# Performance work log

Hardware: AMD Instinct MI355X
Metric: run time of the kernel (lower is better)

The kernel has to match this reference:

```python
import jax, jax.numpy as jnp
from jax import lax
import numpy as np

D_MODEL = 1024
BATCH = 32
SEQ = 2048
DEPTH = 4

N_MIXERS = 3
HEAD_DIM = 64
N_HEADS = D_MODEL // HEAD_DIM
MIX_WIDTH = N_HEADS * HEAD_DIM
Q_BLOCK = 128
ROPE_THETA = 10000.0
NEG_INF = -1e30
PLE_DIM = 256
MAX_POS_OFFSET = 4096
DEEPNORM_ALPHA = (2 * DEPTH) ** 0.25
DEEPNORM_BETA = (8 * DEPTH) ** -0.25
LN_EPS = 1e-5
RMS_EPS = 1e-6

SWA_WINDOW = 128
SWA_KV_HEADS = 4
SWA_GROUP = N_HEADS // SWA_KV_HEADS
SWA_KV = SWA_KV_HEADS * HEAD_DIM
SWA_IN = MIX_WIDTH + 2 * SWA_KV + MIX_WIDTH

MLA_Q_LORA = 384
MLA_KV_LORA = 256
MLA_NOPE = 64
MLA_ROPE = 32
MLA_V = 64
MLA_IN = MLA_Q_LORA + MLA_KV_LORA + MLA_ROPE + MIX_WIDTH

NSA_KV_GROUPS = 4
NSA_GROUP = N_HEADS // NSA_KV_GROUPS
NSA_KV = NSA_KV_GROUPS * HEAD_DIM
CMP_BLOCK = 32
CMP_STRIDE = 16
SEL_BLOCK = 64
N_SEL = 8
SEL_Q_BLOCK = 32
SEL_FORCE = 1e9
NSA_WINDOW = 512
PHI_HIDDEN = 256
NSA_IN = MIX_WIDTH + 6 * NSA_KV + 3 * N_HEADS + MIX_WIDTH


def _layernorm(x, g, b):
    xf = x.astype(jnp.float32)
    mu = xf.mean(-1, keepdims=True)
    var = jnp.square(xf - mu).mean(-1, keepdims=True)
    return ((xf - mu) * lax.rsqrt(var + LN_EPS) * g + b).astype(x.dtype)


def _rmsnorm(x, g):
    xf = x.astype(jnp.float32)
    return (xf * lax.rsqrt(jnp.mean(xf * xf, -1, keepdims=True) + RMS_EPS) * g).astype(x.dtype)


def _rope(x, pos):
    half = x.shape[-1] // 2
    inv = ROPE_THETA ** (-jnp.arange(half, dtype=jnp.float32) / half)
    ang = pos.astype(jnp.float32)[..., None] * inv
    cos = jnp.cos(ang)[:, :, None, :]
    sin = jnp.sin(ang)[:, :, None, :]
    x1 = x[..., :half].astype(jnp.float32)
    x2 = x[..., half:].astype(jnp.float32)
    return jnp.concatenate([x1 * cos - x2 * sin, x2 * cos + x1 * sin], -1).astype(x.dtype)


def _banded_gqa(q, k, v, window, sinks):
    B, S, G, R, D = q.shape
    nb = S // Q_BLOCK
    n_prev = -(-(window - 1) // Q_BLOCK)
    span = (n_prev + 1) * Q_BLOCK
    pad = n_prev * Q_BLOCK
    kp = jnp.pad(k, ((0, 0), (pad, 0), (0, 0), (0, 0)))
    vp = jnp.pad(v, ((0, 0), (pad, 0), (0, 0), (0, 0)))
    qb = q.reshape(B, nb, Q_BLOCK, G, R, D).transpose(1, 0, 2, 3, 4, 5)
    scale = D ** -0.5

    def blk(args):
        b, qblk = args
        start = b * Q_BLOCK
        kb = lax.dynamic_slice_in_dim(kp, start, span, axis=1)
        vb = lax.dynamic_slice_in_dim(vp, start, span, axis=1)
        t = start + jnp.arange(Q_BLOCK)
        j = start - pad + jnp.arange(span)
        mask = (j[None, :] <= t[:, None]) & (j[None, :] > t[:, None] - window) & (j[None, :] >= 0)
        s = jnp.einsum('bqgrd,bkgd->bgrqk', qblk, kb).astype(jnp.float32) * scale
        s = jnp.where(mask, s, NEG_INF)
        if sinks is None:
            pr = jax.nn.softmax(s, axis=-1)
        else:
            snk = jnp.broadcast_to(sinks.astype(jnp.float32).reshape(1, G, R, 1, 1), s.shape[:-1] + (1,))
            pr = jax.nn.softmax(jnp.concatenate([s, snk], -1), axis=-1)[..., :-1]
        return jnp.einsum('bgrqk,bkgd->bqgrd', pr.astype(vb.dtype), vb)

    ob = lax.map(blk, (jnp.arange(nb), qb))
    return ob.transpose(1, 0, 2, 3, 4, 5).reshape(B, S, G, R, D)


def _mla_attention(q_nope, q_rope, k_nope, k_rope, v):
    B, S, H, Dn = q_nope.shape
    Dr = q_rope.shape[-1]
    nb = S // Q_BLOCK
    scale = (Dn + Dr) ** -0.5
    qn = q_nope.reshape(B, nb, Q_BLOCK, H, Dn).transpose(1, 0, 2, 3, 4)
    qr = q_rope.reshape(B, nb, Q_BLOCK, H, Dr).transpose(1, 0, 2, 3, 4)
    kpos = jnp.arange(S)

    def blk(args):
        b, qnb, qrb = args
        t = b * Q_BLOCK + jnp.arange(Q_BLOCK)
        s = (jnp.einsum('bqhd,bkhd->bhqk', qnb, k_nope)
             + jnp.einsum('bqhd,bkd->bhqk', qrb, k_rope)).astype(jnp.float32) * scale
        pr = jax.nn.softmax(jnp.where(kpos[None, :] <= t[:, None], s, NEG_INF), axis=-1)
        return jnp.einsum('bhqk,bkhd->bqhd', pr.astype(v.dtype), v)

    ob = lax.map(blk, (jnp.arange(nb), qn, qr))
    return ob.transpose(1, 0, 2, 3, 4).reshape(B, S, H, v.shape[-1])


def _selected_attention(q, k, v, sel):
    B, S, G, R, D = q.shape
    K = sel.shape[-1]
    n_blk = S // SEL_BLOCK
    nq = S // SEL_Q_BLOCK
    scale = D ** -0.5
    kb = k.reshape(B, n_blk, SEL_BLOCK, G, D).transpose(0, 3, 1, 2, 4)
    vb = v.reshape(B, n_blk, SEL_BLOCK, G, D).transpose(0, 3, 1, 2, 4)
    qb = q.reshape(B, nq, SEL_Q_BLOCK, G, R, D).transpose(1, 0, 2, 3, 4, 5)
    ib = sel.reshape(B, G, nq, SEL_Q_BLOCK, K).transpose(2, 0, 1, 3, 4)
    gather = jax.vmap(jax.vmap(lambda blocks, ids: blocks[ids]))
    offs = jnp.arange(SEL_BLOCK)

    def blk(args):
        b, qblk, iblk = args
        t = b * SEL_Q_BLOCK + jnp.arange(SEL_Q_BLOCK)
        kg = gather(kb, iblk).reshape(B, G, SEL_Q_BLOCK, K * SEL_BLOCK, D)
        vg = gather(vb, iblk).reshape(B, G, SEL_Q_BLOCK, K * SEL_BLOCK, D)
        kpos = (iblk[..., None] * SEL_BLOCK + offs).reshape(B, G, SEL_Q_BLOCK, K * SEL_BLOCK)
        mask = (kpos <= t[None, None, :, None])[:, :, None]
        s = jnp.einsum('bqgrd,bgqkd->bgrqk', qblk, kg).astype(jnp.float32) * scale
        pr = jax.nn.softmax(jnp.where(mask, s, NEG_INF), axis=-1)
        return jnp.einsum('bgrqk,bgqkd->bqgrd', pr.astype(vg.dtype), vg)

    ob = lax.map(blk, (jnp.arange(nq), qb, ib))
    return ob.transpose(1, 0, 2, 3, 4, 5).reshape(B, S, G, R, D)


def _mixer_swa(h, positions, w_in, sinks):
    B, S, _ = h.shape
    proj = h @ w_in
    q, k, v, z = jnp.split(proj, [MIX_WIDTH, MIX_WIDTH + SWA_KV, MIX_WIDTH + 2 * SWA_KV], axis=-1)
    q = _rope(q.reshape(B, S, N_HEADS, HEAD_DIM), positions).reshape(B, S, SWA_KV_HEADS, SWA_GROUP, HEAD_DIM)
    k = _rope(k.reshape(B, S, SWA_KV_HEADS, HEAD_DIM), positions)
    v = v.reshape(B, S, SWA_KV_HEADS, HEAD_DIM)
    o = _banded_gqa(q, k, v, SWA_WINDOW, sinks).reshape(B, S, MIX_WIDTH)
    return o * jax.nn.silu(z)


def _mixer_mla(h, positions, w_in, q_norm, kv_norm, w_uq, w_ukv):
    B, S, _ = h.shape
    proj = h @ w_in
    cq, ckv, kr, z = jnp.split(proj, [MLA_Q_LORA, MLA_Q_LORA + MLA_KV_LORA,
                                      MLA_Q_LORA + MLA_KV_LORA + MLA_ROPE], axis=-1)
    q = (_rmsnorm(cq, q_norm) @ w_uq).reshape(B, S, N_HEADS, MLA_NOPE + MLA_ROPE)
    q_nope = q[..., :MLA_NOPE]
    q_rope = _rope(q[..., MLA_NOPE:], positions)
    kv = (_rmsnorm(ckv, kv_norm) @ w_ukv).reshape(B, S, N_HEADS, MLA_NOPE + MLA_V)
    k_nope = kv[..., :MLA_NOPE]
    v = kv[..., MLA_NOPE:]
    k_rope = _rope(kr[:, :, None, :], positions)[:, :, 0, :]
    o = _mla_attention(q_nope, q_rope, k_nope, k_rope, v).reshape(B, S, MIX_WIDTH)
    return o * jax.nn.silu(z)


def _mixer_nsa(h, positions, w_in, cmp_pos, phi_k1, phi_k2, phi_v1, phi_v2):
    B, S, _ = h.shape
    G, R, D = NSA_KV_GROUPS, NSA_GROUP, HEAD_DIM
    proj = h @ w_in
    cuts = np.cumsum([MIX_WIDTH] + [NSA_KV] * 6 + [3 * N_HEADS]).tolist()
    q, k_c, v_c, k_s, v_s, k_w, v_w, gl, z = jnp.split(proj, cuts, axis=-1)
    q = _rope(q.reshape(B, S, N_HEADS, D), positions).reshape(B, S, G, R, D)
    scale = D ** -0.5
    t_idx = jnp.arange(S)

    n_cmp = (S - CMP_BLOCK) // CMP_STRIDE + 1
    tok = jnp.arange(n_cmp)[:, None] * CMP_STRIDE + jnp.arange(CMP_BLOCK)[None, :]

    def compress(t, w1, w2):
        blocks = t.reshape(B, S, G, D)[:, tok] + cmp_pos[:, None, :]
        flat = blocks.transpose(0, 1, 3, 2, 4).reshape(B, n_cmp, G, CMP_BLOCK * D)
        return jax.nn.silu(flat @ w1) @ w2

    blk_end = tok[:, -1]
    kc = _rope(compress(k_c, phi_k1, phi_k2), positions[:, blk_end])
    vc = compress(v_c, phi_v1, phi_v2)
    cmask = blk_end[None, :] <= t_idx[:, None]
    sc = jnp.einsum('bsgrd,bngd->bgrsn', q, kc).astype(jnp.float32) * scale
    pc = jnp.where(cmask, jax.nn.softmax(jnp.where(cmask, sc, NEG_INF), axis=-1), 0.0)
    o_cmp = jnp.einsum('bgrsn,bngd->bsgrd', pc.astype(vc.dtype), vc)

    n_blk = S // SEL_BLOCK
    n_top = min(N_SEL, n_blk)
    j = jnp.arange(n_blk)
    cstart = tok[:, 0]
    overlap = ((cstart[:, None] < (j[None, :] + 1) * SEL_BLOCK)
               & (cstart[:, None] + CMP_BLOCK > j[None, :] * SEL_BLOCK)).astype(jnp.float32)
    imp = jnp.einsum('bgrsn,nj->bgsj', pc, overlap)
    cur = (t_idx // SEL_BLOCK)[:, None]
    forced = (j[None, :] == 0) | (j[None, :] == cur) | (j[None, :] == cur - 1)
    score = jnp.where(forced, SEL_FORCE, jnp.where(j[None, :] <= cur, imp, -SEL_FORCE))
    _, sel = lax.top_k(score, n_top)
    ks = _rope(k_s.reshape(B, S, G, D), positions)
    o_slc = _selected_attention(q, ks, v_s.reshape(B, S, G, D), sel)

    kw = _rope(k_w.reshape(B, S, G, D), positions)
    o_win = _banded_gqa(q, kw, v_w.reshape(B, S, G, D), NSA_WINDOW, None)

    g = jax.nn.sigmoid(gl.astype(jnp.float32)).astype(h.dtype).reshape(B, S, 3, G, R, 1)
    o = g[:, :, 0] * o_cmp + g[:, :, 1] * o_slc + g[:, :, 2] * o_win
    return o.reshape(B, S, MIX_WIDTH) * jax.nn.silu(z)


def setup_inputs(seed: int = 0) -> dict:
    key = jax.random.key(seed)
    ks = list(jax.random.split(key, 40))

    def nrm(shape, scale):
        return jax.random.normal(ks.pop(), shape, jnp.float32) * scale

    def gain(shape):
        return 1.0 + nrm(shape, 0.02)

    x = nrm((BATCH, SEQ, D_MODEL), 1.0)
    p = nrm((DEPTH, BATCH, SEQ, PLE_DIM), 1.0)
    positions = (jax.random.randint(ks.pop(), (BATCH, 1), 0, MAX_POS_OFFSET, dtype=jnp.int32)
                 + jnp.arange(SEQ, dtype=jnp.int32)[None, :]).astype(jnp.int32)
    return {
        'x': x,
        'p': p,
        'positions': positions,
        'w_out': nrm((DEPTH, MIX_WIDTH, D_MODEL), MIX_WIDTH ** -0.5 * DEEPNORM_BETA),
        'ln_g': gain((DEPTH, D_MODEL)),
        'ln_b': nrm((DEPTH, D_MODEL), 0.02),
        'pe_gate': nrm((DEPTH, D_MODEL, D_MODEL), D_MODEL ** -0.5),
        'pe_proj': nrm((DEPTH, PLE_DIM, D_MODEL), PLE_DIM ** -0.5),
        'l0_w_in': nrm((D_MODEL, SWA_IN), D_MODEL ** -0.5),
        'l0_sinks': nrm((N_HEADS,), 0.5),
# ... rest of the reference not shown
```

## Files before the change

kernel.hip:

```cpp
#include <hip/hip_runtime.h>
#include <hip/hip_cooperative_groups.h>
#include <stdint.h>
#include <stdio.h>
namespace cg = cooperative_groups;

typedef __attribute__((ext_vector_type(8))) short bf16x8;
typedef __attribute__((ext_vector_type(16))) float f32x16;
typedef __attribute__((ext_vector_type(2))) float f32x2_t;
typedef __attribute__((ext_vector_type(2))) __bf16 bf16x2_t;
typedef unsigned short bf16_t;

#define DI __device__ __forceinline__
#define MFMA(a, b, c) __builtin_amdgcn_mfma_f32_32x32x16_bf16((a), (b), (c), 0, 0, 0)

constexpr int SEQ = 2048;
constexpr int NB = 32;
constexpr int MTOK = NB * SEQ;
constexpr int DM = 1024;
constexpr float LOG2E = 1.4426950408889634f;
constexpr float NEGF = -1e30f;
constexpr float DN_ALPHA = 1.681792830507429f;

constexpr size_t al256(size_t x) { return (x + 255) & ~(size_t)255; }
constexpr size_t OFF_WIN0T = 0;
constexpr size_t OFF_WIN1T = OFF_WIN0T + (size_t)2560 * 1024 * 2;
constexpr size_t OFF_WIN2T = OFF_WIN1T + (size_t)1792 * 1024 * 2;
constexpr size_t OFF_WIN3T = OFF_WIN2T + (size_t)3840 * 1024 * 2;
constexpr size_t OFF_WUQT = OFF_WIN3T + (size_t)2560 * 1024 * 2;
constexpr size_t OFF_WUKVT = OFF_WUQT + (size_t)1536 * 384 * 2;
constexpr size_t OFF_PK1T = OFF_WUKVT + (size_t)2048 * 256 * 2;
constexpr size_t OFF_PV1T = OFF_PK1T + (size_t)256 * 2048 * 2;
constexpr size_t OFF_PK2T = OFF_PV1T + (size_t)256 * 2048 * 2;
constexpr size_t OFF_PV2T = OFF_PK2T + (size_t)256 * 256 * 2;
constexpr size_t OFF_WOUTT = OFF_PV2T + (size_t)256 * 256 * 2;
constexpr size_t OFF_PGT = OFF_WOUTT + (size_t)4 * 1024 * 1024 * 2;
constexpr size_t OFF_PPT = OFF_PGT + (size_t)4 * 1024 * 1024 * 2;
constexpr size_t OFF_C1 = OFF_PPT + (size_t)4 * 1024 * 256 * 2;
constexpr size_t OFF_C2 = OFF_C1 + 4 * 1024 * 4;
constexpr size_t OFF_BIAS = OFF_C2 + 4 * 1024 * 4;
constexpr size_t OFF_CS64 = OFF_BIAS + 2 * 256 * 4;
constexpr size_t OFF_CS32 = OFF_CS64 + (size_t)MTOK * 32 * 8;
constexpr size_t OFF_STATS = OFF_CS32 + (size_t)MTOK * 16 * 8;
constexpr size_t OFF_MSTAT = OFF_STATS + (size_t)MTOK * 32 * 4;
constexpr size_t OFF_XB = OFF_MSTAT + (size_t)MTOK * 16 * 4;
constexpr size_t OFF_BIG = OFF_XB + (size_t)MTOK * 1024 * 2;
constexpr size_t BIG_ELEMS = (size_t)MTOK * 5280;
constexpr size_t OFF_BAR = OFF_BIG + BIG_ELEMS * 2 + 65536;
constexpr size_t OFF_PB = OFF_BAR + 16384;
constexpr size_t WS_NEED = OFF_PB + (size_t)4 * MTOK * 256 * 2;

constexpr size_t MK = MTOK;
constexpr size_t BG_PP = MK * 1024;
constexpr size_t SW_Q = 0, SW_K = MK * 1024, SW_VT = MK * 1280, SW_Z = MK * 1536;
constexpr size_t ML_CQ = 0, ML_CKV = MK * 384, ML_Z = MK * 640, ML_KR = MK * 1664, ML_QN = MK * 1696, ML_QR = MK * 2720,
                 ML_KN = MK * 3232, ML_VT = MK * 4256;
constexpr size_t NS_Q = 0, NS_KCR = MK * 1024, NS_VCR = MK * 1280, NS_KS = MK * 1536, NS_VST = MK * 1792, NS_KW = MK * 2048,
                 NS_VWT = MK * 2304, NS_Z = MK * 2560, NS_GL = MK * 3584, NS_HK = MK * 3648, NS_HV = MK * 3712,
                 NS_KC2 = MK * 3776, NS_VCT = MK * 3792;

constexpr int NTHR = 512;
constexpr int LDS_TILE = 256 * 72;
constexpr int LDS_GEMM_BYTES = 4 * LDS_TILE * 2;
constexpr int LDS_ROW_OFF = LDS_GEMM_BYTES;
constexpr int LDS_VEC_OFF = LDS_GEMM_BYTES + 2048;
constexpr int LDS_BYTES = LDS_GEMM_BYTES + 2048 + 4096;
constexpr int ATT_LDS = 73728;

struct Params {
  const float* x; const float* p; const int* pos; const float* w_out; const float* ln_g; const float* ln_b;
  const float* pe_gate; const float* pe_proj;
  const float* l0_w_in; const float* l0_sinks;
  const float* l1_w_in; const float* l1_q_norm; const float* l1_kv_norm; const float* l1_w_uq; const float* l1_w_ukv;
  const float* l2_w_in; const float* l2_cmp_pos; const float* l2_phi_k1; const float* l2_phi_k2; const float* l2_phi_v1; const float* l2_phi_v2;
  const float* l3_w_in; const float* l3_sinks;
  float* out; unsigned char* ws;
};

DI unsigned pack2(float a, float b) { f32x2_t v = {a, b}; bf16x2_t r = __builtin_convertvector(v, bf16x2_t); return __builtin_bit_cast(unsigned, r); }
DI bf16_t f2bf(float a) { return (bf16_t)(pack2(a, 0.f) & 0xffffu); }
DI float bf2f(bf16_t b) { return __uint_as_float(((unsigned)b) << 16); }
DI float bflo(unsigned u) { return __uint_as_float(u << 16); }
DI float bfhi(unsigned u) { return __uint_as_float(u & 0xffff0000u); }
DI float fexp2(float x) { return __builtin_amdgcn_exp2f(x); }
DI float sigmoidf_(float x) { return __builtin_amdgcn_rcpf(1.f + __expf(-x)); }
DI float siluf_(float x) { return x * __builtin_amdgcn_rcpf(1.f + __expf(-x)); }
DI int crow(int reg, int h) { return (reg & 3) + 8 * (reg >> 2) + 4 * h; }
DI float shx(float v, int m) { return __shfl_xor(v, m, 64); }
DI int otid() { int t = threadIdx.x; asm volatile("" : "+v"(t)); return t; }

DI float rowsum16(const float (&v)[16], int c) {
  float w8[8], w4[4], w2[2];
  const bool b4 = c & 16, b3 = c & 8, b2 = c & 4, b1 = c & 2;
#pragma unroll
  for (int k = 0; k < 8; ++k) { float send = b4 ? v[k] : v[k + 8]; float keep = b4 ? v[k + 8] : v[k]; w8[k] = keep + shx(send, 16); }
#pragma unroll
  for (int k = 0; k < 4; ++k) { float send = b3 ? w8[k] : w8[k + 4]; float keep = b3 ? w8[k + 4] : w8[k]; w4[k] = keep + shx(send, 8); }
#pragma unroll
  for (int k = 0; k < 2; ++k) { float send = b2 ? w4[k] : w4[k + 2]; float keep = b2 ? w4[k + 2] : w4[k]; w2[k] = keep + shx(send, 4); }
  float send = b1 ? w2[0] : w2[1]; float keep = b1 ? w2[1] : w2[0];
  float w1 = keep + shx(send, 2);
  return w1 + shx(w1, 1);
}
DI int rowsum_idx(int c) { return ((c >> 4) & 1) * 8 + ((c >> 3) & 1) * 4 + ((c >> 2) & 1) * 2 + ((c >> 1) & 1); }

struct ARowPlain { const bf16_t* A; int lda; DI const bf16_t* operator()(int row, int kt) const { return A + (size_t)row * lda + kt * 64; } };
struct ARowF32 { const float* A; int lda; DI const float* operator()(int row, int kt) const { return A + (size_t)row * lda + kt * 64; } };
struct ARowCmp { const bf16_t* base; DI const bf16_t* operator()(int row, int kt) const {
  int b = row >> 9, n = (row >> 2) & 127, g = row & 3; return base + ((size_t)(b * SEQ + n * 16 + kt)) * 256 + g * 64; } };

typedef unsigned u32x4 __attribute__((ext_vector_type(4)));
typedef float f32x4 __attribute__((ext_vector_type(4)));
DI u32x4 ldg16(const void* p) { return *(const u32x4*)p; }
DI void stg16_nt(void* p, u32x4 v) { __builtin_nontemporal_store(v, (u32x4*)p); }
DI f32x4 ldgf4(const float* p) { return *(const f32x4*)p; }
DI u32x4 cvt8(f32x4 a, f32x4 b) { u32x4 r; r.x = pack2(a.x, a.y); r.y = pack2(a.z, a.w); r.z = pack2(b.x, b.y); r.w = pack2(b.z, b.w); return r; }

struct GR { u32x4 a0, a1, a2, a3, b0, b1, b2, b3; };
#define GL_LOADA(i, kt) { R.a##i = ldg16((const bf16_t*)ar(m0 + lrow + 64 * i, kt) + lkc * 8); \
                          R.b##i = ldg16(Bt + (size_t)(n0 + lrow + 64 * i) * ldb + (kt) * 64 + lkc * 8); }
#define GL_STORE(i) { *(u32x4*)(sA + (lrow + 64 * i) * 72 + lkc * 8) = R.a##i; *(u32x4*)(sB + (lrow + 64 * i) * 72 + lkc * 8) = R.b##i; }

template <bool AF32, class AR>
DI void gemm_first(GR& R, const AR& ar, const bf16_t* __restrict__ Bt, int ldb, int m0, int n0) {
  const int tid = otid();
  const int lrow = tid >> 3, lkc = tid & 7;
  GL_LOADA(0, 0) GL_LOADA(1, 0) GL_LOADA(2, 0) GL_LOADA(3, 0)
}

template <bool AF32, class AR>
DI void gemm_loop(f32x16 (&acc)[4][2], GR& R, const AR& ar, const bf16_t* __restrict__ Bt, int ldb, int m0, int n0, int nk, bf16_t* lds, bool swp) {
  const int tid = otid();
  const int lane = tid & 63, w = tid >> 6, r = lane & 31, h = lane >> 5;
  const int wm = w >> 2, wn = w & 3;
  const int lrow = tid >> 3, lkc = tid & 7;
  for (int kt = 0; kt < nk; ++kt) {
    bf16_t* sA = lds + (kt & 1) * LDS_TILE;
    bf16_t* sB = lds + 2 * LDS_TILE + (kt & 1) * LDS_TILE;
    GL_STORE(0) GL_STORE(1) GL_STORE(2) GL_STORE(3)
    __syncthreads();
    if (kt + 1 < nk) { GL_LOADA(0, kt + 1) GL_LOADA(1, kt + 1) GL_LOADA(2, kt + 1) GL_LOADA(3, kt + 1) }
    __builtin_amdgcn_sched_barrier(0);
    {
      const bf16_t* pa = (swp ? sB : sA) + (wm * 128 + r) * 72 + 8 * h;
      const bf16_t* pb = (swp ? sA : sB) + (wn * 64 + r) * 72 + 8 * h;
#define FR_LOAD(ks, P) { P##a0 = *(const bf16x8*)(pa + (ks) * 16); P##a1 = *(const bf16x8*)(pa + 32 * 72 + (ks) * 16); \
                         P##a2 = *(const bf16x8*)(pa + 64 * 72 + (ks) * 16); P##a3 = *(const bf16x8*)(pa + 96 * 72 + (ks) * 16); \
                         P##b0 = *(const bf16x8*)(pb + (ks) * 16); P##b1 = *(const bf16x8*)(pb + 32 * 72 + (ks) * 16); }
#define FR_MMA(P) { acc[0][0] = MFMA(P##a0, P##b0, acc[0][0]); acc[0][1] = MFMA(P##a0, P##b1, acc[0][1]); \
                    acc[1][0] = MFMA(P##a1, P##b0, acc[1][0]); acc[1][1] = MFMA(P##a1, P##b1, acc[1][1]); \
                    acc[2][0] = MFMA(P##a2, P##b0, acc[2][0]); acc[2][1] = MFMA(P##a2, P##b1, acc[2][1]); \
                    acc[3][0] = MFMA(P##a3, P##b0, acc[3][0]); acc[3][1] = MFMA(P##a3, P##b1, acc[3][1]); }
#pragma unroll
      for (int ks = 0; ks < 4; ++ks) {
        bf16x8 xa0, xa1, xa2, xa3, xb0, xb1;
        FR_LOAD(ks, x)
        FR_MMA(x)
      }
    }
  }
  __syncthreads();
}

DI void acc_zero(f32x16 (&acc)[4][2]) {
#pragma unroll
  for (int i = 0; i < 4; ++i)
#pragma unroll
    for (int j = 0; j < 2; ++j)
#pragma unroll
      for (int q = 0; q < 16; ++q) acc[i][j][q] = 0.f;
}

enum { K_PLAIN = 0, K_ROPE64 = 1, K_ROPE32 = 2, K_VT = 3, K_SILU = 4, K_KC2 = 5, K_VCT = 6, K_NONE = 7 };
struct Seg {
  int kind; bf16_t* dst; int ld; int cbase; int G; int nvalid;
  float* stat; int statbase;
  const float* bias;
};
DI bool seg_swapped(int kind) { return kind != K_VT && kind != K_VCT; }

constexpr int STG = 260;
DI void stage_acc(bf16_t* stg, const f32x16 (&acc)[4][2], int wm, int wn, int r, int h) {
#pragma unroll
  for (int i = 0; i < 4; ++i)
#pragma unroll
    for (int j = 0; j < 2; ++j)
#pragma unroll
      for (int q4 = 0; q4 < 4; ++q4) {
        uint2 pk;
        pk.x = pack2(acc[i][j][4 * q4], acc[i][j][4 * q4 + 1]);
        pk.y = pack2(acc[i][j][4 * q4 + 2], acc[i][j][4 * q4 + 3]);
        *(uint2*)(stg + (wn * 64 + j * 32 + r) * STG + wm * 128 + i * 32 + 8 * q4 + 4 * h) = pk;
      }
}
DI u32x4 stage_read16(const bf16_t* stg, int rr, int c) {
  const uint2 lo = *(const uint2*)(stg + rr * STG + c * 8);
  const uint2 hi = *(const uint2*)(stg + rr * STG + c * 8 + 4);
  u32x4 v; v.x = lo.x; v.y = lo.y; v.z = hi.x; v.w = hi.y; return v;
}
DI void stage_write16(bf16_t* stg, int rr, int c, u32x4 v) {
  *(uint2*)(stg + rr * STG + c * 8) = make_uint2(v.x, v.y);
  *(uint2*)(stg + rr * STG + c * 8 + 4) = make_uint2(v.z, v.w);
}
template <bool NT>
DI void stage_load_tile(bf16_t* stg, const bf16_t* tilebase) {
  const int tid = otid();
  const int r0 = tid >> 5, c = tid & 31;
  const unsigned o0 = (unsigned)(r0 * 1024 + c * 8);
  __builtin_amdgcn_sched_barrier(0);
#pragma unroll
  for (int hf = 0; hf < 2; ++hf) {
#pragma unroll
    for (int it = 8 * hf; it < 8 * hf + 8; ++it) {
      const u32x4* gp = (const u32x4*)(tilebase + (o0 + (unsigned)(it * 16 * 1024)));
      stage_write16(stg, r0 + 16 * it, c, NT ? __builtin_nontemporal_load(gp) : *gp);
    }
    __builtin_amdgcn_sched_barrier(0);
  }
}
DI void stage_store_tile(const bf16_t* stg, bf16_t* tilebase) {
  const int tid = otid();
  const int r0 = tid >> 5, c = tid & 31;
  const unsigned o0 = (unsigned)(r0 * 1024 + c * 8);
#pragma unroll
  for (int it = 0; it < 16; ++it) stg16_nt(tilebase + (o0 + (unsigned)(it * 16 * 1024)), stage_read16(stg, r0 + 16 * it, c));
}

DI void epi_seg(const f32x16 (&acc)[4][2], const Seg& sg0, const Seg& sg1, int m0, int n0, const float* rs, const float2* cs64, const float2* cs32, bf16_t* stg) {
  const int tid = otid();
  const int lane = tid & 63, w = tid >> 6, r = lane & 31, h = lane >> 5;
  const int wm = w >> 2, wn = w & 3;
  const int kind0 = sg0.kind;
  if (kind0 == K_VCT) {
    if (wn == 0) {
#pragma unroll
      for (int i = 0; i < 4; ++i)
#pragma unroll
        for (int q = 0; q < 16; ++q) {
          const int row = m0 + wm * 128 + i * 32 + crow(q, h);
          const int b = row >> 9, n = (row >> 2) & 127, g = row & 3;
#pragma unroll
          for (int j = 0; j < 2; ++j) sg0.dst[((size_t)((b * 4 + g) * 64 + j * 32 + r)) * 128 + n] = f2bf(acc[i][j][q]);
        }
    }
    __syncthreads();
    return;
  }
  if (kind0 == K_VT) {
#pragma unroll
    for (int i = 0; i < 4; ++i)
#pragma unroll
      for (int q4 = 0; q4 < 4; ++q4) {
        const int t0l = wm * 128 + i * 32 + 8 * q4 + 4 * h;
        float s0 = 1.f, s1 = 1.f, s2 = 1.f, s3 = 1.f;
        if (rs) { s0 = rs[t0l]; s1 = rs[t0l + 1]; s2 = rs[t0l + 2]; s3 = rs[t0l + 3]; }
#pragma unroll
        for (int j = 0; j < 2; ++j)
          *(uint2*)(stg + (wn * 64 + j * 32 + r) * STG + t0l) =
              make_uint2(pack2(acc[i][j][4 * q4] * s0, acc[i][j][4 * q4 + 1] * s1), pack2(acc[i][j][4 * q4 + 2] * s2, acc[i][j][4 * q4 + 3] * s3));
      }
    __syncthreads();
    const int b = m0 >> 11, s0 = m0 & (SEQ - 1);
#pragma unroll
    for (int it = 0; it < 16; ++it) {
      const int idx = tid + NTHR * it, rr = idx >> 5, c = idx & 31;
      const int lc = n0 + rr - sg0.cbase, g = lc >> 6, d = lc & 63;
      stg16_nt(sg0.dst + ((size_t)((b * sg0.G + g) * 64 + d)) * SEQ + s0 + c * 8, stage_read16(stg, rr, c));
    }
    __syncthreads();
    return;
  }
  const Seg& sg = wm ? sg1 : sg0;
  const int kind = sg.kind;
  const int lcw = n0 + wm * 128 - sg.cbase;
  const bool wvalid = (kind != K_NONE) && (lcw < sg.nvalid);
  if (wvalid) {
#pragma unroll
    for (int j = 0; j < 2; ++j) {
      const int lrow = wn * 64 + j * 32 + r;
      const float sc = rs ? rs[lrow] : 1.f;
      bf16_t* srow = stg + lrow * STG + wm * 128 + 4 * h;
      if (kind == K_ROPE64 || kind == K_KC2) {
        const int row = m0 + lrow;
        size_t tok = row;
        if (kind == K_KC2) { const int b = row >> 9, n = (row >> 2) & 127; int t = n * 16 + 31; if (t > SEQ - 1) t = SEQ - 1; tok = (size_t)b * SEQ + t; }
        const f32x4* cp = (const f32x4*)(cs64 + tok * 32);
#pragma unroll
        for (int q4 = 0; q4 < 4; ++q4) {
          const f32x4 c01 = cp[(8 * q4 + 4 * h) / 2], c23 = cp[(8 * q4 + 4 * h) / 2 + 1];
          const float cc[4] = {c01.x, c01.z, c23.x, c23.z}, sn[4] = {c01.y, c01.w, c23.y, c23.w};
#pragma unroll
          for (int hd = 0; hd < 2; ++hd) {
            float o1[4], o2[4];
#pragma unroll
            for (int e = 0; e < 4; ++e) {
              const float x1 = acc[2 * hd][j][4 * q4 + e], x2 = acc[2 * hd + 1][j][4 * q4 + e];
              o1[e] = x1 * cc[e] - x2 * sn[e]; o2[e] = x2 * cc[e] + x1 * sn[e];
            }
            *(uint2*)(srow + (2 * hd) * 32 + 8 * q4) = make_uint2(pack2(o1[0], o1[1]), pack2(o1[2], o1[3]));
            *(uint2*)(srow + (2 * hd + 1) * 32 + 8 * q4) = make_uint2(pack2(o2[0], o2[1]), pack2(o2[2], o2[3]));
          }
        }
      } else if (kind == K_ROPE32) {
        const size_t tok = (size_t)(m0 + lrow);
        const f32x4* cp = (const f32x4*)(cs32 + tok * 16);
#pragma unroll
        for (int q4 = 0; q4 < 2; ++q4) {
          const f32x4 c01 = cp[(8 * q4 + 4 * h) / 2], c23 = cp[(8 * q4 + 4 * h) / 2 + 1];
          const float cc[4] = {c01.x, c01.z, c23.x, c23.z}, sn[4] = {c01.y, c01.w, c23.y, c23.w};
#pragma unroll
          for (int i = 0; i < 4; ++i) {
            float o1[4], o2[4];
#pragma unroll
            for (int e = 0; e < 4; ++e) {
// ... 478 lines not shown
}
DI void mla_item(int p, int L, int G, int gi, int& qt, int& bh) {
  if (G == 256) { const int x = L >> 5, lb = L & 31, k = p >> 8; bh = x * 64 + k * 4 + (lb >> 4) * 2 + gi; qt = (k & 1) ? 15 - (lb & 15) : (lb & 15); }
  else { qt = 15 - (p >> 8); bh = (p & 255) * 2 + gi; }
}

DI void phase_attn_swa(const Params& P, const float* sinks, bf16_t* og, unsigned char* smem, int L, int G) {
  bf16_t* big = (bf16_t*)(P.ws + OFF_BIG);
  const int tid0 = otid(), gi = tid0 >> 8, tid = tid0 & 255, lane = tid & 63, w = tid >> 6, r = lane & 31, h = lane >> 5;
  smem += gi * ATT_LDS;
  bf16_t* sK = (bf16_t*)smem; bf16_t* sVt = sK + 64 * 72;
  const float sc = 0.125f * LOG2E;
  for (int it = L; it < 4096; it += G) {
    int qt, bg; gqa_item(it, L, G, gi, qt, bg);
    const int b = bg >> 2, g = bg & 3;
    const int t0 = qt * 32, t = t0 + r, head = g * 4 + w;
    const size_t tok = (size_t)b * SEQ + t;
    bf16x8 qf[4];
#pragma unroll
    for (int ks = 0; ks < 4; ++ks) qf[ks] = *(const bf16x8*)(big + SW_Q + tok * 1024 + head * 64 + ks * 16 + 8 * h);
    f32x16 o0, o1, s[2]; o_zero(o0, o1);
    float m = sinks[head] * LOG2E, l = 1.f;
    const bf16_t* kb = big + SW_K + (size_t)b * SEQ * 256 + g * 64;
    const bf16_t* vb = big + SW_VT + (size_t)((b * 4 + g) * 64) * SEQ;
    const int jlo = (t0 - 127 > 0 ? t0 - 127 : 0) >> 6, jhi = (t0 + 31) >> 6;
    KVR R; kv64_fetch(R, kb, 256, vb, SEQ, jlo * 64, true, tid);
    __syncthreads();
    kv64_store(R, sK, sVt, tid);
    if (jlo < jhi) kv64_fetch(R, kb, 256, vb, SEQ, jlo * 64 + 64, true, tid);
    for (int j = jlo; j <= jhi; ++j) {
      const int key0 = j * 64, cb = (j - jlo) & 1;
      __syncthreads();
      if (j < jhi) kv64_store(R, sK + (cb ^ 1) * KVB64, sVt + (cb ^ 1) * KVB64, tid);
      if (j + 1 < jhi) kv64_fetch(R, kb, 256, vb, SEQ, key0 + 128, true, tid);
      __builtin_amdgcn_sched_barrier(0);
      auto mf = [&](int kk) { const int key = key0 + kk; return key <= t && key > t - 128; };
      attn_step<64, true, 0>(sK + cb * KVB64, sVt + cb * KVB64, qf, o0, o1, m, l, sc, mf, lane, s, 0.f);
    }
    const float il = 1.f / l;
#pragma unroll
    for (int q = 0; q < 16; ++q) { o0[q] *= il; o1[q] *= il; }
    attn_write_staged(o0, o1, og, big + SW_Z, (size_t)b * SEQ + t0, head, lane, (bf16_t*)(smem + 40960) + w * (32 * 72));
  }
}

struct KVR8 { u32x4 k0, k2, v0; };
DI void kv96x8_fetch(KVR8& R, const bf16_t* knbase, const bf16_t* krbase, const bf16_t* vtbase, int key0, int tid) {
  const int row = tid >> 3, kc = tid & 7, rr = (tid & 255) >> 2, rc = tid & 3;
  R.k0 = ldg16(knbase + (size_t)(key0 + row) * 1024 + kc * 8);
  R.k2 = ldg16(krbase + (size_t)(key0 + rr) * 32 + rc * 8);
  R.v0 = ldg16(vtbase + (size_t)row * SEQ + key0 + kc * 8);
}
DI void kv96x8_store(const KVR8& R, bf16_t* sK, bf16_t* sVt, int tid) {
  const int row = tid >> 3, kc = tid & 7, rr = (tid & 255) >> 2, rc = tid & 3;
  *(u32x4*)(sK + row * 104 + kc * 8) = R.k0;
  if (tid < 256) *(u32x4*)(sK + rr * 104 + 64 + rc * 8) = R.k2;
  *(u32x4*)(sVt + row * 72 + kc * 8) = R.v0;
}
DI void mla_item8(int p, int L, int G, int& qt, int& bh) {
  if (G == 256) { const int x = L >> 5, lb = L & 31, k = p >> 8; bh = x * 64 + k * 4 + (lb >> 3); qt = (k & 1) ? 7 - (lb & 7) : (lb & 7); }
  else { qt = 7 - (p >> 9); bh = p & 511; }
}
DI void phase_attn_mla(const Params& P, bf16_t* og, unsigned char* smem, int L, int G) {
  bf16_t* big = (bf16_t*)(P.ws + OFF_BIG);
  const int tid = otid(), lane = tid & 63, w = tid >> 6, r = lane & 31, h = lane >> 5;
  bf16_t* sK = (bf16_t*)smem; bf16_t* sVt = sK + 64 * 104;
  const float sc = 0.10206207261596575f * LOG2E;
  for (int it = L; it < 4096; it += G) {
    int qt, bh; mla_item8(it, L, G, qt, bh);
    const int b = bh >> 4, head = bh & 15;
    const int t0 = qt * 256 + w * 32, t = t0 + r;
    const size_t tok = (size_t)b * SEQ + t;
    bf16x8 qf[6];
#pragma unroll
    for (int ks = 0; ks < 4; ++ks) qf[ks] = *(const bf16x8*)(big + ML_QN + tok * 1024 + head * 64 + ks * 16 + 8 * h);
#pragma unroll
    for (int ks = 0; ks < 2; ++ks) qf[4 + ks] = *(const bf16x8*)(big + ML_QR + tok * 512 + head * 32 + ks * 16 + 8 * h);
    f32x16 o0, o1, s[2]; o_zero(o0, o1);
    float m = NEGF, l = 0.f;
    const bf16_t* knb = big + ML_KN + (size_t)b * SEQ * 1024 + head * 64;
    const bf16_t* krb = big + ML_KR + (size_t)b * SEQ * 32;
    const bf16_t* vb = big + ML_VT + (size_t)((b * 16 + head) * 64) * SEQ;
    const int jhi = (qt * 256 + 255) >> 6;
    KVR8 R; kv96x8_fetch(R, knb, krb, vb, 0, tid);
    __syncthreads();
    kv96x8_store(R, sK, sVt, tid);
    if (0 < jhi) kv96x8_fetch(R, knb, krb, vb, 64, tid);
    for (int j = 0; j <= jhi; ++j) {
      const int key0 = j * 64, cb = j & 1;
      __syncthreads();
      if (j < jhi) kv96x8_store(R, sK + (cb ^ 1) * KVB96, sVt + (cb ^ 1) * KVB96, tid);
      if (j + 1 < jhi) kv96x8_fetch(R, knb, krb, vb, key0 + 128, tid);
      __builtin_amdgcn_sched_barrier(0);
      if (key0 <= t0 + 31) {
        auto mf = [&](int kk) { return key0 + kk <= t; };
        if (key0 + 63 > t0) attn_step<96, true, 0>(sK + cb * KVB96, sVt + cb * KVB96, qf, o0, o1, m, l, sc, mf, lane, s, 0.f);
        else attn_step<96, false, 0>(sK + cb * KVB96, sVt + cb * KVB96, qf, o0, o1, m, l, sc, mf, lane, s, 0.f);
      }
    }
    const float il = 1.f / l;
#pragma unroll
    for (int q = 0; q < 16; ++q) { o0[q] *= il; o1[q] *= il; }
    attn_write_staged(o0, o1, og, big + ML_Z, (size_t)b * SEQ + t0, head, lane, (bf16_t*)(smem + 49152) + w * (32 * 72));
  }
}

DI void tot_store(float* totL, int tid, const f32x16& a, const f32x16& b, float gi) {
#pragma unroll
  for (int k = 0; k < 4; ++k) {
    f32x4 v0 = {a[4 * k] * gi, a[4 * k + 1] * gi, a[4 * k + 2] * gi, a[4 * k + 3] * gi};
    f32x4 v1 = {b[4 * k] * gi, b[4 * k + 1] * gi, b[4 * k + 2] * gi, b[4 * k + 3] * gi};
    *(f32x4*)(totL + ((size_t)(k * 256 + tid)) * 4) = v0;
    *(f32x4*)(totL + ((size_t)((4 + k) * 256 + tid)) * 4) = v1;
  }
}
DI void tot_addto(float* totL, int tid, f32x16& a, f32x16& b, float gi) {
#pragma unroll
  for (int k = 0; k < 4; ++k) {
    const f32x4 v0 = *(const f32x4*)(totL + ((size_t)(k * 256 + tid)) * 4);
    const f32x4 v1 = *(const f32x4*)(totL + ((size_t)((4 + k) * 256 + tid)) * 4);
    a[4 * k] = v0.x + gi * a[4 * k]; a[4 * k + 1] = v0.y + gi * a[4 * k + 1]; a[4 * k + 2] = v0.z + gi * a[4 * k + 2]; a[4 * k + 3] = v0.w + gi * a[4 * k + 3];
    b[4 * k] = v1.x + gi * b[4 * k]; b[4 * k + 1] = v1.y + gi * b[4 * k + 1]; b[4 * k + 2] = v1.z + gi * b[4 * k + 2]; b[4 * k + 3] = v1.w + gi * b[4 * k + 3];
  }
}
DI void phase_attn_nsa(const Params& P, bf16_t* og, unsigned char* smem, int L, int G) {
  bf16_t* big = (bf16_t*)(P.ws + OFF_BIG);
  const int gi = otid() >> 8;
  smem += gi * ATT_LDS;
  bf16_t* sK = (bf16_t*)smem; bf16_t* sVt = sK + 64 * 72;
  float* impL = (float*)(smem + 37376);
  float* scoreL = impL + 4 * 32 * 33;
  unsigned* selL = (unsigned*)(smem + 36864);
  float* totL = (float*)(smem + 37376);
  const float sc = 0.125f * LOG2E;
  for (int it = L; it < 4096; it += G) {
    int tid = threadIdx.x;
    asm volatile("" : "+v"(tid));
    tid &= 255;
    const int lane = tid & 63, w = tid >> 6, r = lane & 31, h = lane >> 5;
    int qt, bg; gqa_item(it, L, G, gi, qt, bg);
    const int b = bg >> 2, g = bg & 3;
    const int t0 = qt * 32, t = t0 + r, head = g * 4 + w;
    const size_t tok = (size_t)b * SEQ + t;
    bf16x8 qf[4];
#pragma unroll
    for (int ks = 0; ks < 4; ++ks) qf[ks] = *(const bf16x8*)(big + NS_Q + tok * 1024 + head * 64 + ks * 16 + 8 * h);
    const bf16_t* glp = big + NS_GL + tok * 64;
    const float g0 = sigmoidf_(bf2f(glp[head])), g1 = sigmoidf_(bf2f(glp[16 + head])), g2 = sigmoidf_(bf2f(glp[32 + head]));
    f32x16 o0, o1, s[2];
    {
      const bf16_t* kb = big + NS_KC2 + (size_t)((b * 4 + g) * 128) * 64;
      const bf16_t* vb = big + NS_VCT + (size_t)((b * 4 + g) * 64) * 128;
      float m = NEGF, l = 0.f;
      KVR R, R2;
      kv64_fetch(R, kb, 64, vb, 128, 0, true, tid);
      kv64_fetch(R2, kb, 64, vb, 128, 64, true, tid);
      __syncthreads();
      kv64_store(R, sK, sVt, tid);
      kv64_store(R2, sK + KVB64, sVt + KVB64, tid);
      __syncthreads();
#pragma unroll
      for (int tile = 0; tile < 2; ++tile) {
        const int key0 = tile * 64;
        auto mf = [&](int kk) { return (key0 + kk) * 16 + 31 <= t; };
        attn_step<64, true, 1>(sK + tile * KVB64, sVt + tile * KVB64, qf, o0, o1, m, l, sc, mf, lane, s, 0.f);
      }
      const float invl = l > 0.f ? 1.f / l : 0.f;
      o_zero(o0, o1);
      float cprev = 0.f;
#pragma unroll
      for (int tile = 0; tile < 2; ++tile) {
        const int key0 = tile * 64;
        auto mf = [&](int kk) { return (key0 + kk) * 16 + 31 <= t; };
        float l2 = 0.f;
        attn_step<64, true, 2>(sK + tile * KVB64, sVt + tile * KVB64, qf, o0, o1, m, l2, sc, mf, lane, s, invl);
#pragma unroll
        for (int sub = 0; sub < 2; ++sub)
#pragma unroll
          for (int s2 = 0; s2 < 2; ++s2) {
            const int Gi = tile * 4 + sub * 2 + s2;
            const int q0 = 8 * s2;
            const float Aj = s[sub][q0] + s[sub][q0 + 1] + s[sub][q0 + 2] + s[sub][q0 + 3];
            const float Bj = s[sub][q0 + 4] + s[sub][q0 + 5] + s[sub][q0 + 6] + s[sub][q0 + 7] + s[sub][q0 + 3];
            const float cx = shx(s[sub][q0 + 7], 32);
            const float add = h ? cx : cprev;
            cprev = cx;
            impL[(w * 32 + r) * 33 + 4 * Gi + 2 * h] = Aj + add;
            impL[(w * 32 + r) * 33 + 4 * Gi + 2 * h + 1] = Bj;
          }
      }
    }
    __syncthreads();
#pragma unroll
    for (int pss = 0; pss < 4; ++pss) {
      const int pair = pss * 256 + tid, q = pair >> 5, j = pair & 31;
      scoreL[q * 33 + j] = impL[(0 * 32 + q) * 33 + j] + impL[(1 * 32 + q) * 33 + j] + impL[(2 * 32 + q) * 33 + j] + impL[(3 * 32 + q) * 33 + j];
    }
    __syncthreads();
#pragma unroll
    for (int pss = 0; pss < 4; ++pss) {
      const int pair = pss * 256 + tid, q = pair >> 5, j = pair & 31;
      const int tq = t0 + q, cur = tq >> 6;
      const bool forced = (j == 0) || (j == cur) || (j == cur - 1);
      const int nf = cur >= 2 ? 3 : cur + 1;
      const int need = 8 - nf;
      const bool cand = (j >= 1) && (j <= cur - 2);
      const float sj = scoreL[q * 33 + j];
      int rank = 0;
      for (int j2 = 1; j2 <= cur - 2; ++j2) {
        const float s2v = scoreL[q * 33 + j2];
        rank += (s2v > sj || (s2v == sj && j2 < j)) ? 1 : 0;
      }
      const bool selected = forced || (cand && rank < need);
      const unsigned long long bal = __ballot(selected);
      if (j == 0) selL[q] = (unsigned)(bal >> (32 * (lane >> 5)));
    }
    __syncthreads();
    const unsigned sel = selL[r];
    unsigned selU = sel;
    selU |= (unsigned)__shfl_xor((int)selU, 1, 64); selU |= (unsigned)__shfl_xor((int)selU, 2, 64); selU |= (unsigned)__shfl_xor((int)selU, 4, 64);
    selU |= (unsigned)__shfl_xor((int)selU, 8, 64); selU |= (unsigned)__shfl_xor((int)selU, 16, 64);
    selU = (unsigned)__builtin_amdgcn_readfirstlane((int)selU);
    tot_store(totL, tid, o0, o1, g0);
    {
      const bf16_t* kb = big + NS_KS + (size_t)b * SEQ * 256 + g * 64;
      const bf16_t* vb = big + NS_VST + (size_t)((b * 4 + g) * 64) * SEQ;
      float m = NEGF, l = 0.f; o_zero(o0, o1);
      const int jhi = (t0 + 31) >> 6;
      KVR R; kv64_fetch(R, kb, 256, vb, SEQ, 0, true, tid);
      __syncthreads();
      kv64_store(R, sK, sVt, tid);
      if (0 < jhi) kv64_fetch(R, kb, 256, vb, SEQ, 64, true, tid);
      for (int j = 0; j <= jhi; ++j) {
        const int key0 = j * 64, cb = j & 1;
        __syncthreads();
        if (j < jhi) kv64_store(R, sK + (cb ^ 1) * KVB64, sVt + (cb ^ 1) * KVB64, tid);
        if (j + 1 < jhi) kv64_fetch(R, kb, 256, vb, SEQ, key0 + 128, true, tid);
        __builtin_amdgcn_sched_barrier(0);
        if ((selU >> j) & 1u) {
          const bool lsel = (sel >> j) & 1u;
          auto mf = [&](int kk) { return lsel && (key0 + kk <= t); };
          if (key0 + 63 > t0) attn_step<64, true, 0>(sK + cb * KVB64, sVt + cb * KVB64, qf, o0, o1, m, l, sc, mf, lane, s, 0.f);
          else attn_step<64, false, 0>(sK + cb * KVB64, sVt + cb * KVB64, qf, o0, o1, m, l, sc, mf, lane, s, 0.f, lsel);
        }
      }
      tot_addto(totL, tid, o0, o1, g1 / l);
      tot_store(totL, tid, o0, o1, 1.f);
    }
    {
      const bf16_t* kb = big + NS_KW + (size_t)b * SEQ * 256 + g * 64;
      const bf16_t* vb = big + NS_VWT + (size_t)((b * 4 + g) * 64) * SEQ;
      float m = NEGF, l = 0.f; o_zero(o0, o1);
      const int jlo = (t0 - 511 > 0 ? t0 - 511 : 0) >> 6, jhi = (t0 + 31) >> 6;
      KVR R; kv64_fetch(R, kb, 256, vb, SEQ, jlo * 64, true, tid);
      __syncthreads();
      kv64_store(R, sK, sVt, tid);
      if (jlo < jhi) kv64_fetch(R, kb, 256, vb, SEQ, jlo * 64 + 64, true, tid);
      for (int j = jlo; j <= jhi; ++j) {
        const int key0 = j * 64, cb = (j - jlo) & 1;
        __syncthreads();
        if (j < jhi) kv64_store(R, sK + (cb ^ 1) * KVB64, sVt + (cb ^ 1) * KVB64, tid);
        if (j + 1 < jhi) kv64_fetch(R, kb, 256, vb, SEQ, key0 + 128, true, tid);
        __builtin_amdgcn_sched_barrier(0);
        auto mf = [&](int kk) { const int key = key0 + kk; return key <= t && key > t - 512; };
        if (key0 + 63 > t0 || key0 <= t0 + 31 - 512) attn_step<64, true, 0>(sK + cb * KVB64, sVt + cb * KVB64, qf, o0, o1, m, l, sc, mf, lane, s, 0.f);
        else attn_step<64, false, 0>(sK + cb * KVB64, sVt + cb * KVB64, qf, o0, o1, m, l, sc, mf, lane, s, 0.f);
      }
      tot_addto(totL, tid, o0, o1, g2 / l);
    }
    __syncthreads();
    attn_write_staged(o0, o1, og, big + NS_Z, (size_t)b * SEQ + t0, head, lane, sK + w * (32 * 72));
    __syncthreads();
  }
}

template <bool XF32>
DI void phase_outproj(const Params& P, int layer, const void* xres, const bf16_t* og, unsigned char* smem, int L, int G) {
  bf16_t* Sb = (bf16_t*)(P.ws + OFF_BIG);
  float* stats = (float*)(P.ws + OFF_STATS);
  const bf16_t* Bt = (const bf16_t*)(P.ws + OFF_WOUTT) + (size_t)layer * 1024 * 1024;
  bf16_t* stg = (bf16_t*)smem;
  GR R;
  ARowPlain ar{og, 1024};
  if (L < 256 * 4) gemm_first<false>(R, ar, Bt, 1024, (L >> 2) * 256, (L & 3) * 256);
  for (int t = L; t < 256 * 4; t += G) {
    const int mt = t >> 2, nt = t & 3;
    const int tid = otid();
    const int lane = tid & 63, w = tid >> 6, r = lane & 31, h = lane >> 5;
    const int wm = w >> 2, wn = w & 3;
    f32x16 acc[4][2]; acc_zero(acc);
    gemm_loop<false>(acc, R, ar, Bt, 1024, mt * 256, nt * 256, 16, (bf16_t*)smem, true);
    if (t + G < 256 * 4) gemm_first<false>(R, ar, Bt, 1024, ((t + G) >> 2) * 256, ((t + G) & 3) * 256);
    __builtin_amdgcn_sched_barrier(0);
    stage_load_tile<true>(stg, (const bf16_t*)xres + (size_t)mt * 256 * 1024 + nt * 256);
    __syncthreads();
#pragma unroll
    for (int j = 0; j < 2; ++j)
#pragma unroll
      for (int ch = 0; ch < 2; ++ch) {
        float s1 = 0.f, s2 = 0.f;
#pragma unroll
        for (int i = 2 * ch; i < 2 * ch + 2; ++i)
#pragma unroll
          for (int q4 = 0; q4 < 4; ++q4) {
            uint2* pp = (uint2*)(stg + (wn * 64 + j * 32 + r) * STG + wm * 128 + i * 32 + 8 * q4 + 4 * h);
            const uint2 xv = *pp;
            uint2 pk;
            pk.x = pack2(DN_ALPHA * bflo(xv.x) + acc[i][j][4 * q4], DN_ALPHA * bfhi(xv.x) + acc[i][j][4 * q4 + 1]);
            pk.y = pack2(DN_ALPHA * bflo(xv.y) + acc[i][j][4 * q4 + 2], DN_ALPHA * bfhi(xv.y) + acc[i][j][4 * q4 + 3]);
            *pp = pk;
            const float f0 = bflo(pk.x), f1 = bfhi(pk.x), f2 = bflo(pk.y), f3 = bfhi(pk.y);
            s1 += (f0 + f1) + (f2 + f3); s2 += (f0 * f0 + f1 * f1) + (f2 * f2 + f3 * f3);
            __builtin_amdgcn_sched_barrier(0);
          }
        s1 += shx(s1, 32); s2 += shx(s2, 32);
        if (h == 0) {
          const size_t row = (size_t)(mt * 256 + wn * 64 + j * 32 + r);
          *(float2*)(stats + row * 32 + (nt * 4 + wm * 2 + ch) * 2) = make_float2(s1, s2);
        }
      }
    __syncthreads();
    stage_store_tile(stg, Sb + (size_t)mt * 256 * 1024 + nt * 256);
    __syncthreads();
  }
}

template <bool LAST>
DI void phase_gate(const Params& P, int layer, unsigned char* smem, int L, int G) {
// ... 255 lines not shown
```

Baseline: 6.593 ms.

## Deepen GEMM prefetch pipeline and stream NSA compressed KV through single LDS buffer

The GEMM main loop now stages the next tile into the alternate LDS buffer and issues global loads two tiles ahead, so there is one barrier per iteration placed after the MMAs rather than before them. The NSA compressed-attention path drops its upfront load of both KV tiles into LDS and instead streams them through a single buffer with kv64_fetch/commit, prefetching the next tile from global while computing the current one. The aim is to hide global-load latency behind MFMA work and cut LDS footprint. The cost is extra register pressure from holding in-flight tiles, and some risk of LDS races if commit does not synchronise correctly, since the second pass re-fetches tile 0.

```diff
diff --git a/kernel.hip b/kernel.hip
--- a/kernel.hip
+++ b/kernel.hip
@@ -133,13 +133,22 @@
   const int lane = tid & 63, w = tid >> 6, r = lane & 31, h = lane >> 5;
   const int wm = w >> 2, wn = w & 3;
   const int lrow = tid >> 3, lkc = tid & 7;
+  {
+    bf16_t* sA = lds; bf16_t* sB = lds + 2 * LDS_TILE;
+    GL_STORE(0) GL_STORE(1) GL_STORE(2) GL_STORE(3)
+  }
+  if (1 < nk) { GL_LOADA(0, 1) GL_LOADA(1, 1) GL_LOADA(2, 1) GL_LOADA(3, 1) }
+  __syncthreads();
   for (int kt = 0; kt < nk; ++kt) {
-    bf16_t* sA = lds + (kt & 1) * LDS_TILE;
-    bf16_t* sB = lds + 2 * LDS_TILE + (kt & 1) * LDS_TILE;
-    GL_STORE(0) GL_STORE(1) GL_STORE(2) GL_STORE(3)
-    __syncthreads();
-    if (kt + 1 < nk) { GL_LOADA(0, kt + 1) GL_LOADA(1, kt + 1) GL_LOADA(2, kt + 1) GL_LOADA(3, kt + 1) }
+    if (kt + 1 < nk) {
+      bf16_t* sA = lds + ((kt + 1) & 1) * LDS_TILE;
+      bf16_t* sB = lds + 2 * LDS_TILE + ((kt + 1) & 1) * LDS_TILE;
+      GL_STORE(0) GL_STORE(1) GL_STORE(2) GL_STORE(3)
+    }
+    if (kt + 2 < nk) { GL_LOADA(0, kt + 2) GL_LOADA(1, kt + 2) GL_LOADA(2, kt + 2) GL_LOADA(3, kt + 2) }
     __builtin_amdgcn_sched_barrier(0);
+    const bf16_t* sA = lds + (kt & 1) * LDS_TILE;
+    const bf16_t* sB = lds + 2 * LDS_TILE + (kt & 1) * LDS_TILE;
     {
       const bf16_t* pa = (swp ? sB : sA) + (wm * 128 + r) * 72 + 8 * h;
       const bf16_t* pb = (swp ? sA : sB) + (wn * 64 + r) * 72 + 8 * h;
@@ -157,8 +166,8 @@
         FR_MMA(x)
       }
     }
-  }
-  __syncthreads();
+    __syncthreads();
+  }
 }
 
 DI void acc_zero(f32x16 (&acc)[4][2]) {
@@ -943,18 +952,15 @@
       const bf16_t* kb = big + NS_KC2 + (size_t)((b * 4 + g) * 128) * 64;
       const bf16_t* vb = big + NS_VCT + (size_t)((b * 4 + g) * 64) * 128;
       float m = NEGF, l = 0.f;
-      KVR R, R2;
-      kv64_fetch(R, kb, 64, vb, 128, 0, true, tid);
-      kv64_fetch(R2, kb, 64, vb, 128, 64, true, tid);
-      __syncthreads();
-      kv64_store(R, sK, sVt, tid);
-      kv64_store(R2, sK + KVB64, sVt + KVB64, tid);
-      __syncthreads();
+      KVR R; kv64_fetch(R, kb, 64, vb, 128, 0, false, tid);
 #pragma unroll
       for (int tile = 0; tile < 2; ++tile) {
         const int key0 = tile * 64;
+        kv64_commit(R, sK, sVt, false, tid);
+        if (tile == 0) kv64_fetch(R, kb, 64, vb, 128, 64, false, tid); else kv64_fetch(R, kb, 64, vb, 128, 0, true, tid);
+        __builtin_amdgcn_sched_barrier(0);
         auto mf = [&](int kk) { return (key0 + kk) * 16 + 31 <= t; };
-        attn_step<64, true, 1>(sK + tile * KVB64, sVt + tile * KVB64, qf, o0, o1, m, l, sc, mf, lane, s, 0.f);
+        attn_step<64, true, 1>(sK, sVt, qf, o0, o1, m, l, sc, mf, lane, s, 0.f);
       }
       const float invl = l > 0.f ? 1.f / l : 0.f;
       o_zero(o0, o1);
@@ -962,9 +968,12 @@
 #pragma unroll
       for (int tile = 0; tile < 2; ++tile) {
         const int key0 = tile * 64;
+        kv64_commit(R, sK, sVt, true, tid);
+        if (tile == 0) kv64_fetch(R, kb, 64, vb, 128, 64, true, tid);
+        __builtin_amdgcn_sched_barrier(0);
         auto mf = [&](int kk) { return (key0 + kk) * 16 + 31 <= t; };
         float l2 = 0.f;
-        attn_step<64, true, 2>(sK + tile * KVB64, sVt + tile * KVB64, qf, o0, o1, m, l2, sc, mf, lane, s, invl);
+        attn_step<64, true, 2>(sK, sVt, qf, o0, o1, m, l2, sc, mf, lane, s, invl);
 #pragma unroll
         for (int sub = 0; sub < 2; ++sub)
 #pragma unroll
```

New measurement: 6.417 ms. 1.03x faster.
